# Kernel tuning notes

Hardware: AMD Instinct MI355X
Metric: run time of the kernel (lower is better)

## Reference

```python
"""Hybrid streaming-encoder trunk: 4 interleaved residual layers.

Layer i uses token mixer (i mod 2):
  0 -> chunked spatial-gating MLP (gMLP SGU, 128-position causal blocks, 16 channel groups)
  1 -> RWKV-7 time mixing (token shift, data-dependent decay, generalized delta-rule state)
Every layer is followed by a gated ConvFFN channel mixer (causal depthwise conv, width 3).
Pre-RMSNorm before every sub-layer, plain residual adds, one final RMSNorm.

Input  x: (BATCH, SEQ, D_MODEL) float32
Output  : (BATCH, SEQ, D_MODEL)
"""
import jax, jax.numpy as jnp
from jax import lax

D_MODEL = 1024
BATCH = 8
SEQ = 4096
DEPTH = 4

CHUNK = 64
N_MIXERS = 2
N_A_LAYERS = (DEPTH + 1) // 2
N_B_LAYERS = DEPTH // 2

SGU_CHUNK = 2 * CHUNK
SGU_HALF = D_MODEL
SGU_GROUPS = 16
SGU_GROUP_DIM = SGU_HALF // SGU_GROUPS

RWKV_HEAD_DIM = 64
RWKV_HEADS = D_MODEL // RWKV_HEAD_DIM
DECAY_LORA = 64
AAA_LORA = 64
GATE_LORA = 160
GN_EPS = 64e-5
N_SHIFT_MIX = 6

FFN_DIM = 2816
CONV_WIDTH = 3
RMS_EPS = 1e-6


def rms_norm(x, g):
    xf = x.astype(jnp.float32)
    y = xf * lax.rsqrt(jnp.mean(xf * xf, axis=-1, keepdims=True) + RMS_EPS)
    return (y * g.astype(jnp.float32)).astype(x.dtype)


def sgu_mixer(h, w_in, b_in, g_v, w_s, b_s, w_out):
    """gMLP spatial gating: out = (u * (W_s v + b)) W_out, W_s lower-triangular per 128-block."""
    B, S, _ = h.shape
    z = jax.nn.gelu(h @ w_in + b_in, approximate=False)
    u, v = jnp.split(z, 2, axis=-1)
    v = rms_norm(v, g_v)
    n_blk = S // SGU_CHUNK
    v = v.reshape(B, n_blk, SGU_CHUNK, SGU_GROUPS, SGU_GROUP_DIM)
    causal = jnp.tril(jnp.ones((SGU_CHUNK, SGU_CHUNK), dtype=bool))
    w_causal = jnp.where(causal[None], w_s, 0)
    v = jnp.einsum('gts,bnsgc->bntgc', w_causal, v) + b_s.T[None, None, :, :, None]
    y = u * v.reshape(B, S, SGU_HALF)
    return y @ w_out


def token_shift(x):
    return jnp.pad(x, ((0, 0), (1, 0), (0, 0)))[:, :-1]


def wkv7_scan(r, w, k, v, a, b):
    """S_t = S_{t-1} diag(w_t) + (S_{t-1} a_t) b_t^T + v_t k_t^T ; y_t = S_t r_t.
    All inputs (B,S,H,N) float32; state (B,H,N_v,N_k)."""
    B, S, H, N = r.shape

    def step(state, inp):
        r_t, w_t, k_t, v_t, a_t, b_t = inp
        sa = jnp.einsum('bhvk,bhk->bhv', state, a_t)
        state = (state * w_t[:, :, None, :]
                 + sa[..., None] * b_t[:, :, None, :]
                 + v_t[..., None] * k_t[:, :, None, :])
        y_t = jnp.einsum('bhvk,bhk->bhv', state, r_t)
        return state, y_t

    xs = tuple(jnp.swapaxes(t, 0, 1) for t in (r, w, k, v, a, b))
    s0 = jnp.zeros((B, H, N, N), jnp.float32)
    _, ys = lax.scan(step, s0, xs)
    return jnp.swapaxes(ys, 0, 1)


def rwkv7_mixer(h, mu, w_r, w_k, w_v, w_o, w0, w1, w2, a0, a1, a2,
                g1, g2, k_k, k_a, r_k, ln_w, ln_b):
    B, S, D = h.shape
    H, N = RWKV_HEADS, RWKV_HEAD_DIM
    f32 = jnp.float32
    xx = token_shift(h) - h
    xr = h + xx * mu[0]
    xw = h + xx * mu[1]
    xk = h + xx * mu[2]
    xv = h + xx * mu[3]
    xa = h + xx * mu[4]
    xg = h + xx * mu[5]
    r = xr @ w_r
    k = xk @ w_k
    v = xv @ w_v
    w = -jax.nn.softplus(-(w0 + jnp.tanh(xw @ w1) @ w2)) - 0.5
    a = jax.nn.sigmoid(a0 + (xa @ a1) @ a2)
    g = jax.nn.sigmoid(xg @ g1) @ g2

    def heads(t):
        return t.reshape(B, S, H, N).astype(f32)

    kk = heads(k * k_k)
    kk = kk * lax.rsqrt(jnp.maximum(jnp.sum(kk * kk, -1, keepdims=True), 1e-24))
    k = k * (1 + (a - 1) * k_a)
    r_h, k_h, v_h, a_h = heads(r), heads(k), heads(v), heads(a)
    decay = jnp.exp(-jnp.exp(heads(w)))
    y = wkv7_scan(r_h, decay, k_h, v_h, -kk, kk * a_h)
    mean = jnp.mean(y, -1, keepdims=True)
    var = jnp.mean(jnp.square(y - mean), -1, keepdims=True)
    y = ((y - mean) * lax.rsqrt(var + GN_EPS)).reshape(B, S, D)
    y = y * ln_w.astype(f32) + ln_b.astype(f32)
    bonus = jnp.sum(r_h * k_h * r_k.astype(f32), -1, keepdims=True) * v_h
    y = (y + bonus.reshape(B, S, D)).astype(h.dtype)
    return (y * g) @ w_o


def conv_ffn(h, w_up, conv_w, conv_b, w_down):
    """Gated MLP with causal depthwise conv (width 3) between up-projection and activation."""
    S = h.shape[1]
    z = h @ w_up
    zp = jnp.pad(z, ((0, 0), (CONV_WIDTH - 1, 0), (0, 0)))
    z = sum(zp[:, j:j + S] * conv_w[j] for j in range(CONV_WIDTH)) + conv_b
    gate, val = jnp.split(z, 2, axis=-1)
    return (jax.nn.silu(gate) * val) @ w_down


def setup_inputs(seed: int = 0) -> dict:
    key = jax.random.key(seed)
    ks = iter(jax.random.split(key, 40))
    f32 = jnp.float32

    def nrm(shape, scale):
        return jax.random.normal(next(ks), shape, f32) * scale

    def gain(shape):
        return 1.0 + 0.05 * jax.random.normal(next(ks), shape, f32)

    D, NA, NB = D_MODEL, N_A_LAYERS, N_B_LAYERS
    H2, F2 = 2 * SGU_HALF, 2 * FFN_DIM
    return {
        "x": nrm((BATCH, SEQ, D), 1.0),
        "norm_mix_g": gain((DEPTH, D)),
        "norm_ffn_g": gain((DEPTH, D)),
        "norm_final_g": gain((D,)),
        "sgu_w_in": nrm((NA, D, H2), D ** -0.5),
        "sgu_b_in": nrm((NA, H2), 0.02),
        "sgu_g_v": gain((NA, SGU_HALF)),
        "sgu_w_s": nrm((NA, SGU_GROUPS, SGU_CHUNK, SGU_CHUNK), 0.5 * SGU_CHUNK ** -0.5),
        "sgu_b_s": gain((NA, SGU_GROUPS, SGU_CHUNK)),
        "sgu_w_out": nrm((NA, SGU_HALF, D), SGU_HALF ** -0.5),
        "rwkv_mu": jax.random.uniform(next(ks), (NB, N_SHIFT_MIX, D), f32),
        "rwkv_w_r": nrm((NB, D, D), D ** -0.5),
        "rwkv_w_k": nrm((NB, D, D), D ** -0.5),
        "rwkv_w_v": nrm((NB, D, D), D ** -0.5),
        "rwkv_w_o": nrm((NB, D, D), D ** -0.5),
        "rwkv_w0": jax.random.uniform(next(ks), (NB, D), f32, minval=-6.0, maxval=-1.0),
        "rwkv_w1": nrm((NB, D, DECAY_LORA), 0.1 * D ** -0.5),
        "rwkv_w2": nrm((NB, DECAY_LORA, D), 0.1 * DECAY_LORA ** -0.5),
        "rwkv_a0": nrm((NB, D), 0.1),
        "rwkv_a1": nrm((NB, D, AAA_LORA), 0.1 * D ** -0.5),
        "rwkv_a2": nrm((NB, AAA_LORA, D), 0.1 * AAA_LORA ** -0.5),
        "rwkv_g1": nrm((NB, D, GATE_LORA), D ** -0.5),
        "rwkv_g2": nrm((NB, GATE_LORA, D), GATE_LORA ** -0.5),
        "rwkv_k_k": 0.85 + 0.05 * jax.random.normal(next(ks), (NB, D), f32),
        "rwkv_k_a": gain((NB, D)),
        "rwkv_r_k": nrm((NB, RWKV_HEADS, RWKV_HEAD_DIM), 0.1),
        "rwkv_ln_w": gain((NB, D)),
        "rwkv_ln_b": nrm((NB, D), 0.02),
        "ffn_w_up": nrm((DEPTH, D, F2), D ** -0.5),
        "ffn_conv_w": nrm((DEPTH, CONV_WIDTH, F2), CONV_WIDTH ** -0.5),
        "ffn_conv_b": nrm((DEPTH, F2), 0.02),
        "ffn_w_down": nrm((DEPTH, FFN_DIM, D), FFN_DIM ** -0.5),
    }


def reference(x, norm_mix_g, norm_ffn_g, norm_final_g,
              sgu_w_in, sgu_b_in, sgu_g_v, sgu_w_s, sgu_b_s, sgu_w_out,
              rwkv_mu, rwkv_w_r, rwkv_w_k, rwkv_w_v, rwkv_w_o,
              rwkv_w0, rwkv_w1, rwkv_w2, rwkv_a0, rwkv_a1, rwkv_a2,
              rwkv_g1, rwkv_g2, rwkv_k_k, rwkv_k_a, rwkv_r_k, rwkv_ln_w, rwkv_ln_b,
              ffn_w_up, ffn_conv_w, ffn_conv_b, ffn_w_down):
    h = x
    for i in range(DEPTH):
        hn = rms_norm(h, norm_mix_g[i])
        j = i // N_MIXERS
        if i % N_MIXERS == 0:
            h = h + sgu_mixer(hn, sgu_w_in[j], sgu_b_in[j], sgu_g_v[j],
                              sgu_w_s[j], sgu_b_s[j], sgu_w_out[j])
        else:
            h = h + rwkv7_mixer(hn, rwkv_mu[j], rwkv_w_r[j], rwkv_w_k[j], rwkv_w_v[j], rwkv_w_o[j],
                                rwkv_w0[j], rwkv_w1[j], rwkv_w2[j],
                                rwkv_a0[j], rwkv_a1[j], rwkv_a2[j],
                                rwkv_g1[j], rwkv_g2[j], rwkv_k_k[j], rwkv_k_a[j], rwkv_r_k[j],
                                rwkv_ln_w[j], rwkv_ln_b[j])
        h = h + conv_ffn(rms_norm(h, norm_ffn_g[i]), ffn_w_up[i], ffn_conv_w[i],
                         ffn_conv_b[i], ffn_w_down[i])
    return rms_norm(h, norm_final_g)
```

## Files before the change

### kernel.hip

```cpp
#include <hip/hip_runtime.h>
#include <hip/hip_cooperative_groups.h>
#include <cstdio>
#include <cstdint>
#include <cmath>
namespace cg = cooperative_groups;
#ifndef MK_PROBE
#define MK_PROBE 0
#endif
#ifndef MK_PROBE_SEL
#define MK_PROBE_SEL 0
#endif
namespace pg8 {
#define PG8_LAS __attribute__((address_space(3)))
typedef unsigned short bf16_t;
typedef short bf16x8 __attribute__((ext_vector_type(8)));
typedef float f32x4 __attribute__((ext_vector_type(4)));
typedef float f32x2 __attribute__((ext_vector_type(2)));
typedef unsigned u32x4 __attribute__((ext_vector_type(4)));
typedef unsigned u32x2 __attribute__((ext_vector_type(2)));
constexpr int BM = 256, BK = 64, HALF = 128, HTB = HALF * BK * 2  , STAGE_BYTES = 8 * HTB, NXCD = 8, WGM = 8;

__host__ __device__ __forceinline__ int lds_byte(int r, int c) { const int st = (r >> 4) * 2 + (c >> 5), rr = r & 15, cc = c & 31, ob = rr * 64 + cc * 2; return st * 1024 + (ob ^ (((ob >> 9) & 1) << 5)); }
__host__ __device__ __forceinline__ void stage_rc(int b, int& R, int& C) { const int st = b / 1024, sb = b % 1024, swz = sb ^ (((sb >> 9) & 1) << 5); R = (st >> 1) * 16 + swz / 64; C = (st & 1) * 32 + (swz % 64) / 2; }
__host__ __device__ __forceinline__ int perm32(int rho) { const int n = rho >> 4, i = rho & 15; return 8 * (i >> 2) + 4 * n + (i & 3); }
// ... 136 lines not shown
constexpr size_t WS_A = 67 * MiB;
constexpr size_t WS_P = 134 * MiB;
constexpr size_t P_R = WS_P, P_K = WS_P + 64 * MiB, P_V = WS_P + 128 * MiB, P_LW = WS_P + 192 * MiB, P_LA = WS_P + 256 * MiB, P_WA = WS_P + 320 * MiB, P_GL = WS_P + 328 * MiB;
constexpr size_t P_U = WS_P, P_SV = WS_P + 64 * MiB;
constexpr size_t P_Z = WS_P, P_ACT = WS_P + 176 * MiB;
constexpr size_t WS_PA = WS_P + 352 * MiB, WS_PB = WS_PA + 2 * MiB, WS_PV = WS_PB + 2 * MiB;
constexpr size_t WS_END = WS_PV + 2 * MiB;

struct Args {
    const float* in[32]; float* out; unsigned char* ws; int ph_lo, ph_hi;
};
enum { I_X = 0, I_NMIX, I_NFFN, I_NFIN, I_SWIN, I_SBIN, I_SGV, I_SWS, I_SBS, I_SWOUT, I_MU, I_WR, I_WK, I_WV, I_WO, I_W0, I_W1, I_W2, I_A0, I_A1, I_A2, I_G1, I_G2, I_KK, I_KA, I_RK, I_LNW, I_LNB, I_FUP, I_FCW, I_FCB, I_FDN };

__device__ __forceinline__ float bf2f(unsigned short b) { return __uint_as_float((unsigned)b << 16); }
__device__ __forceinline__ float bflo(unsigned w) { return __uint_as_float(w << 16); }
__device__ __forceinline__ float bfhi(unsigned w) { return __uint_as_float(w & 0xffff0000u); }
__device__ __forceinline__ float wave_sum(float v) {
#pragma unroll
    for (int o = 1; o < 64; o <<= 1) v += __shfl_xor(v, o);
    return v;
}
__device__ __forceinline__ float row_rstd(const float* P, int row) { const f32x4* p = (const f32x4*)(P + (size_t)row * 16); const f32x4 a = p[0], b = p[1], c = p[2], d = p[3];
    const float s = ((a.x + a.y) + (a.z + a.w)) + ((b.x + b.y) + (b.z + b.w)) + ((c.x + c.y) + (c.z + c.w)) + ((d.x + d.y) + (d.z + d.w)); return rsqrtf(s * (1.f / D) + RMS_EPS); }
template <int CTRL> __device__ __forceinline__ float dpp_f(float v) { return __int_as_float(__builtin_amdgcn_mov_dpp(__float_as_int(v), CTRL, 0xf, 0xf, true)); }
__device__ __forceinline__ float sum8(float v) { v += dpp_f<0x141>(v); v += dpp_f<0xB1>(v); v += dpp_f<0x4E>(v); return v; }
__device__ __forceinline__ float sigmoidf_(float x) { return 1.f / (1.f + __expf(-x)); }

template <bool SCALE> struct EpiStore {
    static constexpr bool PERM = true;
    bf16_t* O; int ldc; int tsh; size_t split_stride; const float* ss;
    __device__ __forceinline__ void operator()(const f32x4 (&acc)[2][2][4][2], const Unit& u, int wr, int wc, int fr, int fq) const {
        bf16_t* base = O + (size_t)(u.pn >> tsh) * split_stride + (size_t)(u.pm * 256 + wr * 64 + fr) * ldc + (u.pn & ((1 << tsh) - 1)) * 256 + wc * 32 + 8 * fq;
        const int row0 = u.pm * 256 + wr * 64 + fr;
#pragma unroll
        for (int ai = 0; ai < 2; ++ai)
#pragma unroll
            for (int m = 0; m < 4; ++m) {
                const float rs = SCALE ? row_rstd(ss, row0 + ai * 128 + m * 16) : 1.f;
                bf16_t* rowp = base + (size_t)(ai * 128 + m * 16) * ldc;
#pragma unroll
                for (int bj = 0; bj < 2; ++bj) { const f32x4 v0 = acc[ai][bj][m][0] * rs, v1 = acc[ai][bj][m][1] * rs;
                    u32x4 w; w.x = cvt_pk_bf16(v0[0], v0[1]); w.y = cvt_pk_bf16(v0[2], v0[3]); w.z = cvt_pk_bf16(v1[0], v1[1]); w.w = cvt_pk_bf16(v1[2], v1[3]);
                    *(u32x4*)(rowp + bj * 128) = w; } }
    }
};
struct EpiSguIn {
    static constexpr bool PERM = true;
    bf16_t* U; bf16_t* V; const float* ss; const float* bias; float* ssv;
    __device__ __forceinline__ void operator()(const f32x4 (&acc)[2][2][4][2], const Unit& u, int wr, int wc, int fr, int fq) const {
        const bool isv = u.pn >= 4; bf16_t* base = isv ? V : U; const int colt = (u.pn & 3) * 256 + wc * 32 + 8 * fq, bcol = u.pn * 256 + wc * 32 + 8 * fq;
        f32x4 bv[2][2];
#pragma unroll
        for (int bj = 0; bj < 2; ++bj)
#pragma unroll
            for (int n = 0; n < 2; ++n) bv[bj][n] = *(const f32x4*)(bias + bcol + bj * 128 + 4 * n);
#pragma unroll
        for (int ai = 0; ai < 2; ++ai)
#pragma unroll
            for (int m = 0; m < 4; ++m) { const int row = u.pm * 256 + ai * 128 + wr * 64 + m * 16 + fr;
                const float rs = row_rstd(ss, row); float s = 0.f;
                bf16_t* rowp = base + (size_t)row * D + colt;
#pragma unroll
                for (int bj = 0; bj < 2; ++bj) { f32x4 v0 = acc[ai][bj][m][0] * rs + bv[bj][0], v1 = acc[ai][bj][m][1] * rs + bv[bj][1];
                    const f32x2 a = pg8::gelu_pk((f32x2){v0[0], v0[1]}), b = pg8::gelu_pk((f32x2){v0[2], v0[3]}), c = pg8::gelu_pk((f32x2){v1[0], v1[1]}), d = pg8::gelu_pk((f32x2){v1[2], v1[3]});
                    s += (a.x * a.x + a.y * a.y) + (b.x * b.x + b.y * b.y) + (c.x * c.x + c.y * c.y) + (d.x * d.x + d.y * d.y);
                    u32x4 w; w.x = cvt_pk_bf16(a.x, a.y); w.y = cvt_pk_bf16(b.x, b.y); w.z = cvt_pk_bf16(c.x, c.y); w.w = cvt_pk_bf16(d.x, d.y);
                    *(u32x4*)(rowp + bj * 128) = w; }
                if (isv) { s += __shfl_xor(s, 16); s += __shfl_xor(s, 32); if (fq == 0) ssv[(size_t)row * 16 + (u.pn - 4) * 4 + wc] = s; } }
    }
};
struct EpiResid {
    static constexpr bool PERM = true;
    float* h; bf16_t* hb; float* ssn;
    __device__ __forceinline__ void operator()(const f32x4 (&acc)[2][2][4][2], const Unit& u, int wr, int wc, int fr, int fq) const {
        const int colt = u.pn * 256 + wc * 32 + 8 * fq;
#pragma unroll
        for (int ai = 0; ai < 2; ++ai)
#pragma unroll
            for (int m = 0; m < 4; ++m) { const int row = u.pm * 256 + ai * 128 + wr * 64 + m * 16 + fr; float s = 0.f;
                float* hp = h + (size_t)row * D + colt; bf16_t* bp = hb + (size_t)row * D + colt;
#pragma unroll
                for (int bj = 0; bj < 2; ++bj) { const f32x4 v0 = *(const f32x4*)(hp + bj * 128) + acc[ai][bj][m][0], v1 = *(const f32x4*)(hp + bj * 128 + 4) + acc[ai][bj][m][1];
                    *(f32x4*)(hp + bj * 128) = v0; *(f32x4*)(hp + bj * 128 + 4) = v1;
                    s += (v0[0] * v0[0] + v0[1] * v0[1]) + (v0[2] * v0[2] + v0[3] * v0[3]) + (v1[0] * v1[0] + v1[1] * v1[1]) + (v1[2] * v1[2] + v1[3] * v1[3]);
                    u32x4 w; w.x = cvt_pk_bf16(v0[0], v0[1]); w.y = cvt_pk_bf16(v0[2], v0[3]); w.z = cvt_pk_bf16(v1[0], v1[1]); w.w = cvt_pk_bf16(v1[2], v1[3]);
                    *(u32x4*)(bp + bj * 128) = w; }
                s += __shfl_xor(s, 16); s += __shfl_xor(s, 32); if (fq == 0) ssn[(size_t)row * 16 + u.pn * 4 + wc] = s; }
    }
};
template <int CTRL> __device__ __forceinline__ f32x4 dpp4(f32x4 v) { f32x4 r; r.x = dpp_f<CTRL>(v.x); r.y = dpp_f<CTRL>(v.y); r.z = dpp_f<CTRL>(v.z); r.w = dpp_f<CTRL>(v.w); return r; }
struct EpiFfnUp {
    static constexpr bool PERM = true;
    bf16_t* ACT; const float* ss; const float* cw; const float* cb;
    __device__ __forceinline__ void conv4(f32x4& z0, f32x4& z1, f32x4& z2, f32x4& z3, const float (&rs)[4], const int (&tt)[4], const float* wcol, const float* bcol, int fr) const {
        const f32x4 w0 = *(const f32x4*)wcol, w1 = *(const f32x4*)(wcol + FF2), w2 = *(const f32x4*)(wcol + 2 * FF2), bb = *(const f32x4*)bcol;
#pragma unroll
        for (int e = 0; e < 4; ++e) {
            float cur = z3[e] * rs[3], c1 = dpp_f<0x121>(cur), c2 = dpp_f<0x122>(cur);
#define CONV_STEP(ZM, ZP, MI, HASP) { float prv = cur, p1 = c1, p2 = c2; if (HASP) { prv = ZP[e] * rs[MI - (HASP)]; p1 = dpp_f<0x121>(prv); p2 = dpp_f<0x122>(prv); } \
            float y1 = (fr == 0) ? p1 : c1, y2 = (fr < 2) ? p2 : c2; if (tt[MI] < 1) y1 = 0.f; if (tt[MI] < 2) y2 = 0.f; \
            ZM[e] = w0[e] * y2 + w1[e] * y1 + w2[e] * cur + bb[e]; cur = prv; c1 = p1; c2 = p2; }
            CONV_STEP(z3, z2, 3, 1) CONV_STEP(z2, z1, 2, 1) CONV_STEP(z1, z0, 1, 1) CONV_STEP(z0, z0, 0, 0)
#undef CONV_STEP
            asm volatile("" : "+v"(z0[e]), "+v"(z1[e]), "+v"(z2[e]), "+v"(z3[e]));
        }
    }
    __device__ __forceinline__ void operator()(f32x4 (&acc)[2][2][4][2], const Unit& u, int wr, int wc, int fr, int fq) const {
        const int f0 = u.pn * 128 + wc * 32 + 8 * fq;
#pragma unroll
        for (int ai = 0; ai < 2; ++ai) {
            const int gbase = u.pm * 248 - 2 + 62 * (2 * ai + wr) + fr;
            float rs[4]; int tt[4];
#pragma unroll
            for (int m = 0; m < 4; ++m) { const int g = gbase + 16 * m; const int gc = g < 0 ? 0 : (g >= M ? M - 1 : g); rs[m] = row_rstd(ss, gc); tt[m] = g & (SEQ - 1); asm volatile("" : "+v"(rs[m]) :: "memory"); }
#pragma unroll
            for (int n = 0; n < 2; ++n) {
                conv4(acc[ai][0][0][n], acc[ai][0][1][n], acc[ai][0][2][n], acc[ai][0][3][n], rs, tt, cw + f0 + 4 * n, cb + f0 + 4 * n, fr);
                asm volatile("" ::: "memory");
                conv4(acc[ai][1][0][n], acc[ai][1][1][n], acc[ai][1][2][n], acc[ai][1][3][n], rs, tt, cw + FF + f0 + 4 * n, cb + FF + f0 + 4 * n, fr);
                asm volatile("" ::: "memory");
#pragma unroll
                for (int m = 0; m < 4; ++m) { const int g = gbase + 16 * m;
                    if ((m > 0 || fr >= 2) && g < M) { const f32x4 gt = acc[ai][0][m][n], vl = acc[ai][1][m][n]; f32x4 o;
#pragma unroll
                        for (int e = 0; e < 4; ++e) o[e] = gt[e] * sigmoidf_(gt[e]) * vl[e];
                        u32x2 w; w.x = cvt_pk_bf16(o[0], o[1]); w.y = cvt_pk_bf16(o[2], o[3]);
                        *(u32x2*)(ACT + (size_t)g * FF + f0 + 4 * n) = w; } }
            }
        }
    }
};
struct EpiRkv {
    static constexpr bool PERM = true;
    bf16_t* R; bf16_t* WA; bf16_t* GL;
    __device__ __forceinline__ void operator()(const f32x4 (&acc)[2][2][4][2], const Unit& u, int wr, int wc, int fr, int fq) const {
        const int mode = u.pn < 12 ? 0 : (u.pn == 12 ? 1 : 2);
        bf16_t* base; int ldc, colt;
// ... 19 lines not shown
    }
};

typedef const __attribute__((address_space(4))) Args* CA;
struct Ctx { LAS unsigned char* lds; int tid, lane, wave, G, bid; };

__device__ __forceinline__ void conv_mat(const Ctx& c, const float* src, int ldsrc, int K, int N, int Kp, int Np, bf16_t* dst, int ldd, int n_off, int k_off, const float* sc, int mode, int rot) {
    LAS float* tile = (LAS float*)c.lds;
    const int nnb = Np / 64, nit = (Kp / 64) * nnb; const int start = (c.bid + c.G - (rot % c.G)) % c.G;
    for (int it = start; it < nit; it += c.G) {
        const int kb = it / nnb, nb = it % nnb, k0 = kb * 64, n0 = nb * 64;
#pragma unroll
        for (int j = 0; j < 8; ++j) { const int kk = (c.tid >> 6) + 8 * j, nn = c.tid & 63, k = k0 + kk, n = n0 + nn; float v = 0.f;
            if (src && k < K && n < N) { v = src[(size_t)k * ldsrc + n]; if (mode == 1) v *= sc[k]; else if (mode == 2) v *= (1.f - sc[k]); }
            tile[nn * 65 + kk] = v; }
        __syncthreads();
        { const int nn = c.tid >> 3, cc = c.tid & 7; const LAS float* s = tile + nn * 65 + 8 * cc;
            u32x4 o; o.x = cvt_pk_bf16(s[0], s[1]); o.y = cvt_pk_bf16(s[2], s[3]); o.z = cvt_pk_bf16(s[4], s[5]); o.w = cvt_pk_bf16(s[6], s[7]);
            *(u32x4*)(dst + (size_t)(n_off + n0 + nn) * ldd + k_off + k0 + 8 * cc) = o; }
        __syncthreads();
    }
}

__device__ __forceinline__ void phase_prologue(const Ctx& c, CA a) {
    float* ss = (float*)(a->ws + WS_PA);
    const int gw = c.bid * 8 + c.wave, NGW = c.G * 8;
    bf16_t* hb = (bf16_t*)(a->ws + WS_A);
    for (int m = gw; m < M; m += NGW) {
        const f32x4* xr = (const f32x4*)(a->in[I_X] + (size_t)m * D) + c.lane; f32x4* hr = (f32x4*)(a->out + (size_t)m * D) + c.lane; u32x2* br = (u32x2*)(hb + (size_t)m * D) + c.lane;
        float s = 0.f;
#pragma unroll
        for (int j = 0; j < 4; ++j) { const f32x4 v = xr[64 * j]; s += (v.x * v.x + v.y * v.y) + (v.z * v.z + v.w * v.w); hr[64 * j] = v; u32x2 w; w.x = cvt_pk_bf16(v.x, v.y); w.y = cvt_pk_bf16(v.z, v.w); br[64 * j] = w; }
        s = wave_sum(s); if (c.lane < 16) ss[(size_t)m * 16 + c.lane] = c.lane == 0 ? s : 0.f;
    }
    int rot = 0;
    for (int j = 0; j < 2; ++j) {
        unsigned char* wj = a->ws + WS_WSTAT + (size_t)j * WJ_STRIDE;
        conv_mat(c, a->in[I_SWIN] + (size_t)j * D * 2048, 2048, D, 2048, D, 2048, (bf16_t*)(wj + WJ_IN), D, 0, 0, a->in[I_NMIX] + (size_t)(2 * j) * D, 1, rot); rot += 512;
        conv_mat(c, a->in[I_SWOUT] + (size_t)j * D * D, D, D, D, D, D, (bf16_t*)(wj + WJ_OUT), D, 0, 0, nullptr, 0, rot); rot += 256;
        const float* mu = a->in[I_MU] + (size_t)j * 6 * D; bf16_t* rkv = (bf16_t*)(wj + WJ_RKV);
#define CONV_BIG(IDX, Q, MUB) do { conv_mat(c, a->in[IDX] + (size_t)j * D * D, D, D, D, D, D, rkv, 2048, (Q) * 1024, 0, mu + (MUB) * D, 2, rot); rot += 256; \
            conv_mat(c, a->in[IDX] + (size_t)j * D * D, D, D, D, D, D, rkv, 2048, (Q) * 1024, 1024, mu + (MUB) * D, 1, rot); rot += 256; } while (0)
        CONV_BIG(I_WR, 0, 0); CONV_BIG(I_WK, 1, 2); CONV_BIG(I_WV, 2, 3);
#undef CONV_BIG
        conv_mat(c, a->in[I_W1] + (size_t)j * D * 64, 64, D, 64, D, 64, rkv, 2048, 3072, 0, mu + 1 * D, 2, rot); rot += 16;
        conv_mat(c, a->in[I_W1] + (size_t)j * D * 64, 64, D, 64, D, 64, rkv, 2048, 3072, 1024, mu + 1 * D, 1, rot); rot += 16;
        conv_mat(c, a->in[I_A1] + (size_t)j * D * 64, 64, D, 64, D, 64, rkv, 2048, 3136, 0, mu + 4 * D, 2, rot); rot += 16;
        conv_mat(c, a->in[I_A1] + (size_t)j * D * 64, 64, D, 64, D, 64, rkv, 2048, 3136, 1024, mu + 4 * D, 1, rot); rot += 16;
        conv_mat(c, nullptr, 0, 0, 0, 2048, 128, rkv, 2048, 3200, 0, nullptr, 0, rot); rot += 64;
        conv_mat(c, a->in[I_G1] + (size_t)j * D * 160, 160, D, 160, D, 256, rkv, 2048, 3328, 0, mu + 5 * D, 2, rot); rot += 64;
        conv_mat(c, a->in[I_G1] + (size_t)j * D * 160, 160, D, 160, D, 256, rkv, 2048, 3328, 1024, mu + 5 * D, 1, rot); rot += 64;
        bf16_t* l2wa = (bf16_t*)(wj + WJ_L2WA);
        conv_mat(c, a->in[I_W2] + (size_t)j * 64 * D, D, 64, D, 64, D, l2wa, 128, 0, 0, nullptr, 0, rot); rot += 16;
        conv_mat(c, nullptr, 0, 0, 0, 64, D, l2wa, 128, 0, 64, nullptr, 0, rot); rot += 16;
        conv_mat(c, nullptr, 0, 0, 0, 64, D, l2wa, 128, 1024, 0, nullptr, 0, rot); rot += 16;
        conv_mat(c, a->in[I_A2] + (size_t)j * 64 * D, D, 64, D, 64, D, l2wa, 128, 1024, 64, nullptr, 0, rot); rot += 16;
        conv_mat(c, a->in[I_G2] + (size_t)j * 160 * D, D, 160, D, 256, D, (bf16_t*)(wj + WJ_L2G), 256, 0, 0, nullptr, 0, rot); rot += 64;
        conv_mat(c, a->in[I_WO] + (size_t)j * D * D, D, D, D, D, D, (bf16_t*)(wj + WJ_O), D, 0, 0, nullptr, 0, rot); rot += 256;
    }
// ... 81 lines not shown

__device__ __forceinline__ void phase_rwkv_prep(const Ctx& c, CA a, int layer) {
    const float* ss = (const float*)(a->ws + WS_PA); const float* g = a->in[I_NMIX] + (size_t)layer * D;
    bf16_t* hn = (bf16_t*)(a->ws + WS_A);
    const int gw = c.bid * 8 + c.wave, NGW = c.G * 8;
    f32x4 gg[4];
#pragma unroll
    for (int j = 0; j < 4; ++j) gg[j] = *((const f32x4*)g + c.lane + 64 * j);
    for (int m = gw; m < M; m += NGW) {
        const float rs = row_rstd(ss, m);
        const f32x4* hr = (const f32x4*)(a->out + (size_t)m * D) + c.lane; const int prow = (m >> 12) * SEQP + PADR + (m & (SEQ - 1));
        u32x2* br = (u32x2*)(hn + (size_t)prow * D) + c.lane;
#pragma unroll
        for (int j = 0; j < 4; ++j) { const f32x4 v = hr[64 * j] * rs * gg[j]; u32x2 w; w.x = cvt_pk_bf16(v.x, v.y); w.y = cvt_pk_bf16(v.z, v.w); br[64 * j] = w; }
    }
    for (int r = gw; r < BATCH * PADR; r += NGW) { const int prow = (r / PADR) * SEQP + (r % PADR); u32x2* br = (u32x2*)(hn + (size_t)prow * D) + c.lane;
#pragma unroll
        for (int j = 0; j < 4; ++j) br[64 * j] = (u32x2){0u, 0u}; }
}

__device__ __forceinline__ f32x4 bf4lo(u32x4 w) { return (f32x4){bflo(w.x), bfhi(w.x), bflo(w.y), bfhi(w.y)}; }
__device__ __forceinline__ f32x4 bf4hi(u32x4 w) { return (f32x4){bflo(w.z), bfhi(w.z), bflo(w.w), bfhi(w.w)}; }
__device__ __forceinline__ float hsum4(f32x4 p) { return (p.x + p.y) + (p.z + p.w); }
__device__ __forceinline__ void phase_scan(const Ctx& c, CA a, int j, int rp_unused) {
    LAS float* BIG = (LAS float*)c.lds; LAS float* VB = BIG + 2 * 5 * 2048; LAS float* YB = VB + 3 * 2048; LAS float* BON = YB + 2 * 2048;
    bf16_t* R = (bf16_t*)(a->ws + P_R); const bf16_t* Kb = (const bf16_t*)(a->ws + P_K); const bf16_t* Vb = (const bf16_t*)(a->ws + P_V);
    const bf16_t* LWb = (const bf16_t*)(a->ws + P_LW); const bf16_t* LAb = (const bf16_t*)(a->ws + P_LA); const bf16_t* Gb = (const bf16_t*)(a->ws + WS_A);
    const bool cons = c.tid < 256;
    constexpr int NCH = SEQ / 32;
    for (int unit = c.bid; unit < BATCH * 16; unit += c.G) {
        const int b = unit >> 4, hh = unit & 15;
        __syncthreads();
        if (cons) {
            const int rp = c.tid >> 3, q = c.tid & 7;
            f32x4 S00 = (f32x4){0.f, 0.f, 0.f, 0.f}, S01 = S00, S10 = S00, S11 = S00;
            __syncthreads();
            for (int i = 0; i <= NCH; ++i) {
                if (i < NCH) {
                    const LAS float* bg = BIG + (i & 1) * 5 * 2048 + 8 * q;
                    const LAS f32x4* pw = (const LAS f32x4*)bg; const LAS f32x4* pa = (const LAS f32x4*)(bg + 2048); const LAS f32x4* pb = (const LAS f32x4*)(bg + 2 * 2048);
                    const LAS f32x4* pk = (const LAS f32x4*)(bg + 3 * 2048); const LAS f32x4* pr = (const LAS f32x4*)(bg + 4 * 2048);
                    const LAS float* pv = VB + (i % 3) * 2048 + 2 * rp; LAS float* py = YB + (i & 1) * 2048 + 2 * rp;
                    f32x4 a0v = pa[0], a1v = pa[1], w0v = pw[0], w1v = pw[1], b0v = pb[0], b1v = pb[1], k0v = pk[0], k1v = pk[1], r0v = pr[0], r1v = pr[1];
                    f32x2 vv = *(const LAS f32x2*)pv;
#pragma unroll 2
                    for (int t = 0; t < 32; ++t) {
                        const int tn = (t + 1) & 31;
                        const f32x4 na0 = pa[tn * 16], na1 = pa[tn * 16 + 1], nw0 = pw[tn * 16], nw1 = pw[tn * 16 + 1], nb0 = pb[tn * 16], nb1 = pb[tn * 16 + 1],
                                    nk0 = pk[tn * 16], nk1 = pk[tn * 16 + 1], nr0 = pr[tn * 16], nr1 = pr[tn * 16 + 1];
                        const f32x2 nvv = *(const LAS f32x2*)(pv + tn * 64);
                        const float sa0 = sum8(hsum4(S00 * a0v + S01 * a1v)), sa1 = sum8(hsum4(S10 * a0v + S11 * a1v));
                        S00 = S00 * w0v + sa0 * b0v + vv.x * k0v; S01 = S01 * w1v + sa0 * b1v + vv.x * k1v;
                        S10 = S10 * w0v + sa1 * b0v + vv.y * k0v; S11 = S11 * w1v + sa1 * b1v + vv.y * k1v;
                        const float y0 = sum8(hsum4(S00 * r0v + S01 * r1v)), y1 = sum8(hsum4(S10 * r0v + S11 * r1v));
                        if (q == 0) *(LAS f32x2*)(py + t * 64) = (f32x2){y0, y1};
                        a0v = na0; a1v = na1; w0v = nw0; w1v = nw1; b0v = nb0; b1v = nb1; k0v = nk0; k1v = nk1; r0v = nr0; r1v = nr1; vv = nvv;
                    }
                }
                __syncthreads();
            }
        } else {
            const int pt = c.tid - 256, st = pt >> 3, sc = (pt & 7) * 8, ch = hh * 64 + sc;
            const float* pp = a->in[I_W0] + (size_t)j * D + ch; const f32x4 w0a = *(const f32x4*)pp, w0b = *(const f32x4*)(pp + 4);
            pp = a->in[I_A0] + (size_t)j * D + ch; const f32x4 a0a = *(const f32x4*)pp, a0b = *(const f32x4*)(pp + 4);
            pp = a->in[I_KK] + (size_t)j * D + ch; const f32x4 kka = *(const f32x4*)pp, kkb = *(const f32x4*)(pp + 4);
            pp = a->in[I_KA] + (size_t)j * D + ch; const f32x4 kaa = *(const f32x4*)pp, kab = *(const f32x4*)(pp + 4);
            pp = a->in[I_RK] + (size_t)j * D + ch; const f32x4 rka = *(const f32x4*)pp, rkb = *(const f32x4*)(pp + 4);
            pp = a->in[I_LNW] + (size_t)j * D + ch; const f32x4 lwa = *(const f32x4*)pp, lwb = *(const f32x4*)(pp + 4);
            pp = a->in[I_LNB] + (size_t)j * D + ch; const f32x4 lba = *(const f32x4*)pp, lbb = *(const f32x4*)(pp + 4);
            const size_t gbase = ((size_t)b * SEQ + st) * D + ch;
            u32x4 qr = *(const u32x4*)(R + gbase), qk = *(const u32x4*)(Kb + gbase), qv = *(const u32x4*)(Vb + gbase), qlw = *(const u32x4*)(LWb + gbase), qla = *(const u32x4*)(LAb + gbase), qg = qr;
#define SCAN_STAGE(n) { \
                f32x4 rr[2] = {bf4lo(qr), bf4hi(qr)}, kk_[2] = {bf4lo(qk), bf4hi(qk)}, vv_[2] = {bf4lo(qv), bf4hi(qv)}, lw_[2] = {bf4lo(qlw), bf4hi(qlw)}, la_[2] = {bf4lo(qla), bf4hi(qla)}; \
                const f32x4 w0_[2] = {w0a, w0b}, a0_[2] = {a0a, a0b}, kkp_[2] = {kka, kkb}, kap_[2] = {kaa, kab}, rkp_[2] = {rka, rkb}; \
                f32x4 dec[2], av[2], kn[2], kp[2]; float n2 = 0.f, bon = 0.f; \
                _Pragma("unroll") for (int h2 = 0; h2 < 2; ++h2) _Pragma("unroll") for (int e = 0; e < 4; ++e) { \
                    const float xw = -(w0_[h2][e] + lw_[h2][e]); const float sp = xw > 20.f ? xw : log1pf(expf(xw)); \
                    dec[h2][e] = expf(-expf(-sp - 0.5f)); av[h2][e] = 1.f / (1.f + expf(-(a0_[h2][e] + la_[h2][e]))); \
                    kn[h2][e] = kk_[h2][e] * kkp_[h2][e]; n2 += kn[h2][e] * kn[h2][e]; \
                    kp[h2][e] = kk_[h2][e] * (1.f + (av[h2][e] - 1.f) * kap_[h2][e]); bon += rr[h2][e] * kp[h2][e] * rkp_[h2][e]; } \
                n2 = sum8(n2); bon = sum8(bon); const float inv = rsqrtf(fmaxf(n2, 1e-24f)); \
                LAS float* bg = BIG + ((n) & 1) * 5 * 2048 + st * 64 + sc; \
                _Pragma("unroll") for (int h2 = 0; h2 < 2; ++h2) { const f32x4 kq = kn[h2] * inv; \
                    *(LAS f32x4*)(bg + 4 * h2) = dec[h2]; *(LAS f32x4*)(bg + 2048 + 4 * h2) = -kq; *(LAS f32x4*)(bg + 2 * 2048 + 4 * h2) = kq * av[h2]; \
                    *(LAS f32x4*)(bg + 3 * 2048 + 4 * h2) = kp[h2]; *(LAS f32x4*)(bg + 4 * 2048 + 4 * h2) = rr[h2]; \
                    *(LAS f32x4*)(VB + ((n) % 3) * 2048 + st * 64 + sc + 4 * h2) = vv_[h2]; } \
                if ((pt & 7) == 0) BON[((n) % 3) * 32 + st] = bon; }
#define SCAN_LOAD(n) { const size_t go = gbase + (size_t)(n) * 32 * D; qr = *(const u32x4*)(R + go); qk = *(const u32x4*)(Kb + go); qv = *(const u32x4*)(Vb + go); qlw = *(const u32x4*)(LWb + go); qla = *(const u32x4*)(LAb + go); }
            SCAN_STAGE(0)
            SCAN_LOAD(1)
            __syncthreads();
            for (int i = 0; i <= NCH; ++i) {
                u32x4 nr = qr, nk = qk, nv = qv, nlw = qlw, nla = qla, ng = qg;
                if (i + 2 < NCH) { const size_t go = gbase + (size_t)(i + 2) * 32 * D; nr = *(const u32x4*)(R + go); nk = *(const u32x4*)(Kb + go); nv = *(const u32x4*)(Vb + go); nlw = *(const u32x4*)(LWb + go); nla = *(const u32x4*)(LAb + go); }
                if (i < NCH) ng = *(const u32x4*)(Gb + gbase + (size_t)i * 32 * D);
                if (i >= 1) {
                    const int n = i - 1; const LAS float* yp = YB + (n & 1) * 2048 + st * 64 + sc; const LAS float* vp = VB + (n % 3) * 2048 + st * 64 + sc;
                    const f32x4 y0 = *(const LAS f32x4*)yp, y1 = *(const LAS f32x4*)(yp + 4), v0 = *(const LAS f32x4*)vp, v1 = *(const LAS f32x4*)(vp + 4); const float bon = BON[(n % 3) * 32 + st];
                    const float mean = sum8(hsum4(y0) + hsum4(y1)) * (1.f / 64.f); const f32x4 d0 = y0 - mean, d1 = y1 - mean;
                    const float rstd = rsqrtf(sum8(hsum4(d0 * d0) + hsum4(d1 * d1)) * (1.f / 64.f) + GN_EPS);
                    const f32x4 o0 = (d0 * rstd * lwa + lba + bon * v0) * bf4lo(qg), o1 = (d1 * rstd * lwb + lbb + bon * v1) * bf4hi(qg);
                    u32x4 w; w.x = cvt_pk_bf16(o0.x, o0.y); w.y = cvt_pk_bf16(o0.z, o0.w); w.z = cvt_pk_bf16(o1.x, o1.y); w.w = cvt_pk_bf16(o1.z, o1.w);
                    *(u32x4*)(R + gbase + (size_t)n * 32 * D) = w;
                }
                qg = ng;
                if (i + 1 < NCH) { SCAN_STAGE(i + 1) qr = nr; qk = nk; qv = nv; qlw = nlw; qla = nla; }
                __syncthreads();
            }
#undef SCAN_STAGE
#undef SCAN_LOAD
        }
    }
}

__device__ __forceinline__ void phase_final(const Ctx& c, CA a) {
    const float* ss = (const float*)(a->ws + WS_PA); const float* g = a->in[I_NFIN];
    const int gw = c.bid * 8 + c.wave, NGW = c.G * 8;
    f32x4 gg[4];
#pragma unroll
    for (int j = 0; j < 4; ++j) gg[j] = *((const f32x4*)g + c.lane + 64 * j);
    for (int m = gw; m < M; m += NGW) {
        const float rs = row_rstd(ss, m);
        f32x4* hr = (f32x4*)(a->out + (size_t)m * D) + c.lane;
#pragma unroll
        for (int j = 0; j < 4; ++j) hr[64 * j] = hr[64 * j] * rs * gg[j];
    }
// ... 67 lines not shown
    __syncthreads();
}

constexpr int SLOTS = 11, NPH = 2 + 4 * SLOTS;
__host__ __device__ inline bool phase_active(int p) {
    if (p == 0 || p == NPH - 1) return true;
    const int i = (p - 1) / SLOTS, s = (p - 1) % SLOTS;
    if (s >= 5) return s == 6 || s == 10;
    return (i & 1) ? true : (s < 3);
}

__global__ void __launch_bounds__(512, 2) mk_fwd(Args a_) {
    extern __shared__ __attribute__((aligned(16))) unsigned char lds_raw[];
    int tid_ = threadIdx.x, bid_ = blockIdx.x, G_ = gridDim.x;
    volatile LAS unsigned* xst = (volatile LAS unsigned*)((LAS unsigned char*)lds_raw + 131072 + 64);
    if (tid_ < 2) xst[tid_] = 0u;
    __syncthreads();
    const XcdBarrier xbar = xcd_barrier_post((unsigned*)(a_.ws + WS_CTL), xst);
    CA a = (CA)__builtin_amdgcn_kernarg_segment_ptr();
    const int ph_lo = a_.ph_lo, ph_hi = a_.ph_hi;
    for (int p = ph_lo; p < ph_hi; ++p) {
        if (!phase_active(p)) continue;
        const int PL = (p - 1) / SLOTS, PS = (p - 1) % SLOTS; (void)PL; (void)PS;
        const int nrep = (MK_PROBE && p > 0 && p < NPH - 1 && (MK_PROBE_SEL)) ? 2 : 1;
        for (int rp = 0; rp < nrep; ++rp) {
        if (rp) cg::this_grid().sync();
        asm volatile("" : "+s"(a), "+s"(bid_), "+s"(G_)); asm volatile("" : "+v"(tid_));
        Ctx c; c.lds = (LAS unsigned char*)lds_raw; c.tid = tid_; c.lane = c.tid & 63; c.wave = __builtin_amdgcn_readfirstlane(c.tid >> 6); c.G = G_; c.bid = bid_;
        bf16_t* regA = (bf16_t*)(a->ws + WS_A);
        if (p == 0) phase_prologue(c, a);
        else if (p == NPH - 1) phase_final(c, a);
        else {
            const int layer = (p - 1) / SLOTS, s = (p - 1) % SLOTS, j = layer >> 1;
            unsigned char* wj = a->ws + WS_WSTAT + (size_t)j * WJ_STRIDE;
            float* ss_mix = (float*)(a->ws + WS_PA); float* ss_ffn = (float*)(a->ws + WS_PB); float* ss_next = ss_mix;
            if (s < 5 && !(layer & 1)) {
                if (s == 0) {
                    pg8::Gemm g{regA, (const bf16_t*)(wj + WJ_IN), M, 2048, D, D}; pg8::StaticOrder S; S.init(M / 256, 2048, c.G, c.bid);
                    EpiSguIn E{(bf16_t*)(a->ws + P_U), (bf16_t*)(a->ws + P_SV), ss_mix, a->in[I_SBIN] + (size_t)j * 2048, (float*)(a->ws + WS_PV)};
                    pg8::gemm_phase<EpiSguIn, pg8::StaticOrder, 0, false, true>(c.lds, c.tid, g, S, E);
                } else if (s == 1) { phase_ffn_weights(c, a, layer); phase_sgu_spatial(c, a, j, rp); }
                else {
                    pg8::Gemm g{(const bf16_t*)(a->ws + P_U), (const bf16_t*)(wj + WJ_OUT), M, D, D, D}; pg8::StaticOrder S; S.init(M / 256, D, c.G, c.bid);
                    EpiResid E{a->out, regA, ss_ffn};
                    pg8::gemm_phase<EpiResid, pg8::StaticOrder, 0, false, true>(c.lds, c.tid, g, S, E);
                }
            } else if (s < 5) {
                if (s == 0) phase_rwkv_prep(c, a, layer);
                else if (s == 1) {
                    pg8::Gemm g{regA, (const bf16_t*)(wj + WJ_RKV), M, 3584, 2048, D}; pg8::StaticOrder S; S.init(M / 256, 3584, c.G, c.bid);
                    EpiRkv E{(bf16_t*)(a->ws + P_R), (bf16_t*)(a->ws + P_WA), (bf16_t*)(a->ws + P_GL)};
                    pg8::gemm_phase<EpiRkv, pg8::StaticOrder, 1, true, true>(c.lds, c.tid, g, S, E);
                } else if (s == 2) {
                    { int kq = 128; asm volatile("" : "+s"(kq)); pg8::Gemm g{(const bf16_t*)(a->ws + P_WA), (const bf16_t*)(wj + WJ_L2WA), M, 2048, kq, kq}; pg8::StaticOrder S; S.init(M / 256, 2048, c.G, c.bid);
                      EpiStore<false> E{(bf16_t*)(a->ws + P_LW), D, 2, (size_t)M * D, nullptr};
                      pg8::gemm_phase<EpiStore<false>, pg8::StaticOrder, 0, false, true>(c.lds, c.tid, g, S, E); }
                    asm volatile("" : "+s"(a), "+s"(c.bid), "+s"(c.G), "+s"(wj)); asm volatile("" : "+v"(c.tid));
                    { int kq = 256; asm volatile("" : "+s"(kq)); pg8::Gemm g{(const bf16_t*)(a->ws + P_GL), (const bf16_t*)(wj + WJ_L2G), M, D, kq, kq}; pg8::StaticOrder S; S.init(M / 256, D, c.G, c.bid);
                      EpiStore<false> E{regA, D, 2, 0, nullptr};
                      pg8::gemm_phase<EpiStore<false>, pg8::StaticOrder, 0, false, true>(c.lds, c.tid, g, S, E); }
                } else if (s == 3) { if (c.bid >= 128) { Ctx c2 = c; c2.bid = c.bid - 128; c2.G = c.G - 128; phase_ffn_weights(c2, a, layer); } else phase_scan(c, a, j, rp); }
                else {
                    pg8::Gemm g{(const bf16_t*)(a->ws + P_R), (const bf16_t*)(wj + WJ_O), M, D, D, D}; pg8::StaticOrder S; S.init(M / 256, D, c.G, c.bid);
                    EpiResid E{a->out, regA, ss_ffn};
                    pg8::gemm_phase<EpiResid, pg8::StaticOrder, 0, false, true>(c.lds, c.tid, g, S, E);
                }
            }
            else if (s == 6) {
                pg8::Gemm g{regA - 2 * D, (const bf16_t*)(a->ws + WS_WFFN), M, FF2, D, D}; pg8::StaticOrder S; S.init(133, FF2, c.G, c.bid);
                EpiFfnUp E{(bf16_t*)(a->ws + P_ACT), ss_ffn, a->in[I_FCW] + (size_t)layer * 3 * FF2, a->in[I_FCB] + (size_t)layer * FF2};
                pg8::gemm_phase<EpiFfnUp, pg8::StaticOrder, 2, false, true>(c.lds, c.tid, g, S, E);
            }
            else {
                pg8::Gemm g{(const bf16_t*)(a->ws + P_ACT), (const bf16_t*)(a->ws + WS_WDOWN), M, D, FF, FF}; pg8::StaticOrder S; S.init(M / 256, D, c.G, c.bid);
                EpiResid E{a->out, regA, ss_next};
                pg8::gemm_phase<EpiResid, pg8::StaticOrder, 0, false, true>(c.lds, c.tid, g, S, E);
            }
        }
        }
        if (p + 1 < ph_hi) { if (p == 0) cg::this_grid().sync(); else xcd_barrier(xbar); }
    }
}

constexpr int LDS_BYTES = 147456;
// ... 30 lines not shown
```

Before: 7.314 ms.

## Batch epilogue loads, pack conv math, fast scan intrinsics, overlap layer-2 weight prep

Several unrelated changes go in together. Row-rstd and residual loads in the GEMM epilogues are batched so their memory latency overlaps, and the ConvFFN depthwise conv is repacked into f32x2 pairs with a precomputed sequence-start check. The RWKV scan uses fast exp/log/rcp intrinsics and raises wave priority for the consumer waves. Conversion of the second SGU layer's static weights moves out of the prologue into the idle blocks during the layer-1 scan, hiding that work behind the scan. Fast intrinsics lower precision, and a probe path now redirects scan output when rp is nonzero.

```diff
diff --git a/kernel.hip b/kernel.hip
--- a/kernel.hip
+++ b/kernel.hip
@@ -182,6 +182,16 @@
 }
 __device__ __forceinline__ float row_rstd(const float* P, int row) { const f32x4* p = (const f32x4*)(P + (size_t)row * 16); const f32x4 a = p[0], b = p[1], c = p[2], d = p[3];
     const float s = ((a.x + a.y) + (a.z + a.w)) + ((b.x + b.y) + (b.z + b.w)) + ((c.x + c.y) + (c.z + c.w)) + ((d.x + d.y) + (d.z + d.w)); return rsqrtf(s * (1.f / D) + RMS_EPS); }
+__device__ __forceinline__ void row_rstd4(const float* P, int row0, int rstride, int lo, int hi, float (&rs)[4]) {
+    f32x4 p[4][4];
+#pragma unroll
+    for (int m = 0; m < 4; ++m) { int r = row0 + m * rstride; r = r < lo ? lo : (r > hi ? hi : r); const f32x4* q = (const f32x4*)(P + (size_t)r * 16);
+#pragma unroll
+        for (int k = 0; k < 4; ++k) p[m][k] = q[k]; }
+#pragma unroll
+    for (int m = 0; m < 4; ++m) { const f32x4 a = p[m][0], b = p[m][1], c = p[m][2], d = p[m][3];
+        const float s = ((a.x + a.y) + (a.z + a.w)) + ((b.x + b.y) + (b.z + b.w)) + ((c.x + c.y) + (c.z + c.w)) + ((d.x + d.y) + (d.z + d.w)); rs[m] = rsqrtf(s * (1.f / D) + RMS_EPS); }
+}
 template <int CTRL> __device__ __forceinline__ float dpp_f(float v) { return __int_as_float(__builtin_amdgcn_mov_dpp(__float_as_int(v), CTRL, 0xf, 0xf, true)); }
 __device__ __forceinline__ float sum8(float v) { v += dpp_f<0x141>(v); v += dpp_f<0xB1>(v); v += dpp_f<0x4E>(v); return v; }
 __device__ __forceinline__ float sigmoidf_(float x) { return 1.f / (1.f + __expf(-x)); }
@@ -215,10 +225,11 @@
 #pragma unroll
             for (int n = 0; n < 2; ++n) bv[bj][n] = *(const f32x4*)(bias + bcol + bj * 128 + 4 * n);
 #pragma unroll
-        for (int ai = 0; ai < 2; ++ai)
+        for (int ai = 0; ai < 2; ++ai) {
+            float rs4[4]; row_rstd4(ss, u.pm * 256 + ai * 128 + wr * 64 + fr, 16, 0, M - 1, rs4);
 #pragma unroll
             for (int m = 0; m < 4; ++m) { const int row = u.pm * 256 + ai * 128 + wr * 64 + m * 16 + fr;
-                const float rs = row_rstd(ss, row); float s = 0.f;
+                const float rs = rs4[m]; float s = 0.f;
                 bf16_t* rowp = base + (size_t)row * D + colt;
 #pragma unroll
                 for (int bj = 0; bj < 2; ++bj) { f32x4 v0 = acc[ai][bj][m][0] * rs + bv[bj][0], v1 = acc[ai][bj][m][1] * rs + bv[bj][1];
@@ -226,7 +237,7 @@
                     s += (a.x * a.x + a.y * a.y) + (b.x * b.x + b.y * b.y) + (c.x * c.x + c.y * c.y) + (d.x * d.x + d.y * d.y);
                     u32x4 w; w.x = cvt_pk_bf16(a.x, a.y); w.y = cvt_pk_bf16(b.x, b.y); w.z = cvt_pk_bf16(c.x, c.y); w.w = cvt_pk_bf16(d.x, d.y);
                     *(u32x4*)(rowp + bj * 128) = w; }
-                if (isv) { s += __shfl_xor(s, 16); s += __shfl_xor(s, 32); if (fq == 0) ssv[(size_t)row * 16 + (u.pn - 4) * 4 + wc] = s; } }
+                if (isv) { s += __shfl_xor(s, 16); s += __shfl_xor(s, 32); if (fq == 0) ssv[(size_t)row * 16 + (u.pn - 4) * 4 + wc] = s; } } }
     }
 };
 struct EpiResid {
@@ -235,17 +246,25 @@
     __device__ __forceinline__ void operator()(const f32x4 (&acc)[2][2][4][2], const Unit& u, int wr, int wc, int fr, int fq) const {
         const int colt = u.pn * 256 + wc * 32 + 8 * fq;
 #pragma unroll
-        for (int ai = 0; ai < 2; ++ai)
-#pragma unroll
-            for (int m = 0; m < 4; ++m) { const int row = u.pm * 256 + ai * 128 + wr * 64 + m * 16 + fr; float s = 0.f;
+        for (int ai = 0; ai < 2; ++ai) {
+            const int rowb = u.pm * 256 + ai * 128 + wr * 64 + fr;
+            f32x4 pre[4][2][2];
+#pragma unroll
+            for (int m = 0; m < 4; ++m)
+#pragma unroll
+                for (int bj = 0; bj < 2; ++bj) { const float* hp = h + (size_t)(rowb + m * 16) * D + colt + bj * 128; pre[m][bj][0] = *(const f32x4*)hp; pre[m][bj][1] = *(const f32x4*)(hp + 4); }
+#pragma unroll
+            for (int m = 0; m < 4; ++m) { const int row = rowb + m * 16; float s = 0.f;
                 float* hp = h + (size_t)row * D + colt; bf16_t* bp = hb + (size_t)row * D + colt;
 #pragma unroll
-                for (int bj = 0; bj < 2; ++bj) { const f32x4 v0 = *(const f32x4*)(hp + bj * 128) + acc[ai][bj][m][0], v1 = *(const f32x4*)(hp + bj * 128 + 4) + acc[ai][bj][m][1];
+                for (int bj = 0; bj < 2; ++bj) { const f32x4 v0 = pre[m][bj][0] + acc[ai][bj][m][0], v1 = pre[m][bj][1] + acc[ai][bj][m][1];
                     *(f32x4*)(hp + bj * 128) = v0; *(f32x4*)(hp + bj * 128 + 4) = v1;
                     s += (v0[0] * v0[0] + v0[1] * v0[1]) + (v0[2] * v0[2] + v0[3] * v0[3]) + (v1[0] * v1[0] + v1[1] * v1[1]) + (v1[2] * v1[2] + v1[3] * v1[3]);
                     u32x4 w; w.x = cvt_pk_bf16(v0[0], v0[1]); w.y = cvt_pk_bf16(v0[2], v0[3]); w.z = cvt_pk_bf16(v1[0], v1[1]); w.w = cvt_pk_bf16(v1[2], v1[3]);
                     *(u32x4*)(bp + bj * 128) = w; }
                 s += __shfl_xor(s, 16); s += __shfl_xor(s, 32); if (fq == 0) ssn[(size_t)row * 16 + u.pn * 4 + wc] = s; }
+            asm volatile("" ::: "memory");
+        }
     }
 };
 template <int CTRL> __device__ __forceinline__ f32x4 dpp4(f32x4 v) { f32x4 r; r.x = dpp_f<CTRL>(v.x); r.y = dpp_f<CTRL>(v.y); r.z = dpp_f<CTRL>(v.z); r.w = dpp_f<CTRL>(v.w); return r; }
@@ -255,14 +274,16 @@
     __device__ __forceinline__ void conv4(f32x4& z0, f32x4& z1, f32x4& z2, f32x4& z3, const float (&rs)[4], const int (&tt)[4], const float* wcol, const float* bcol, int fr) const {
         const f32x4 w0 = *(const f32x4*)wcol, w1 = *(const f32x4*)(wcol + FF2), w2 = *(const f32x4*)(wcol + 2 * FF2), bb = *(const f32x4*)bcol;
 #pragma unroll
-        for (int e = 0; e < 4; ++e) {
-            float cur = z3[e] * rs[3], c1 = dpp_f<0x121>(cur), c2 = dpp_f<0x122>(cur);
-#define CONV_STEP(ZM, ZP, MI, HASP) { float prv = cur, p1 = c1, p2 = c2; if (HASP) { prv = ZP[e] * rs[MI - (HASP)]; p1 = dpp_f<0x121>(prv); p2 = dpp_f<0x122>(prv); } \
-            float y1 = (fr == 0) ? p1 : c1, y2 = (fr < 2) ? p2 : c2; if (tt[MI] < 1) y1 = 0.f; if (tt[MI] < 2) y2 = 0.f; \
-            ZM[e] = w0[e] * y2 + w1[e] * y1 + w2[e] * cur + bb[e]; cur = prv; c1 = p1; c2 = p2; }
+        for (int e = 0; e < 4; e += 2) {
+            const f32x2 w0p = {w0[e], w0[e + 1]}, w1p = {w1[e], w1[e + 1]}, w2p = {w2[e], w2[e + 1]}, bp = {bb[e], bb[e + 1]};
+            f32x2 cur = (f32x2){z3[e], z3[e + 1]} * rs[3];
+            f32x2 c1 = {dpp_f<0x121>(cur.x), dpp_f<0x121>(cur.y)}, c2 = {dpp_f<0x122>(cur.x), dpp_f<0x122>(cur.y)};
+#define CONV_STEP(ZM, ZP, MI, HASP) { f32x2 prv = cur, p1 = c1, p2 = c2; if (HASP) { prv = (f32x2){ZP[e], ZP[e + 1]} * rs[MI - (HASP)]; p1 = (f32x2){dpp_f<0x121>(prv.x), dpp_f<0x121>(prv.y)}; p2 = (f32x2){dpp_f<0x122>(prv.x), dpp_f<0x122>(prv.y)}; } \
+            f32x2 y1 = (fr == 0) ? p1 : c1, y2 = (fr < 2) ? p2 : c2; if (tt[MI] < 1) y1 = (f32x2){0.f, 0.f}; if (tt[MI] < 2) y2 = (f32x2){0.f, 0.f}; \
+            const f32x2 o = w0p * y2 + (w1p * y1 + (w2p * cur + bp)); ZM[e] = o.x; ZM[e + 1] = o.y; cur = prv; c1 = p1; c2 = p2; }
             CONV_STEP(z3, z2, 3, 1) CONV_STEP(z2, z1, 2, 1) CONV_STEP(z1, z0, 1, 1) CONV_STEP(z0, z0, 0, 0)
 #undef CONV_STEP
-            asm volatile("" : "+v"(z0[e]), "+v"(z1[e]), "+v"(z2[e]), "+v"(z3[e]));
+            asm volatile("" : "+v"(z0[e]), "+v"(z1[e]), "+v"(z2[e]), "+v"(z3[e]), "+v"(z0[e + 1]), "+v"(z1[e + 1]), "+v"(z2[e + 1]), "+v"(z3[e + 1]));
         }
     }
     __device__ __forceinline__ void operator()(f32x4 (&acc)[2][2][4][2], const Unit& u, int wr, int wc, int fr, int fq) const {
@@ -271,8 +292,12 @@
         for (int ai = 0; ai < 2; ++ai) {
             const int gbase = u.pm * 248 - 2 + 62 * (2 * ai + wr) + fr;
             float rs[4]; int tt[4];
-#pragma unroll
-            for (int m = 0; m < 4; ++m) { const int g = gbase + 16 * m; const int gc = g < 0 ? 0 : (g >= M ? M - 1 : g); rs[m] = row_rstd(ss, gc); tt[m] = g & (SEQ - 1); asm volatile("" : "+v"(rs[m]) :: "memory"); }
+            row_rstd4(ss, gbase, 16, 0, M - 1, rs);
+            asm volatile("" : "+v"(rs[0]), "+v"(rs[1]), "+v"(rs[2]), "+v"(rs[3]) :: "memory");
+            { const int g0 = u.pm * 248 - 2 + 62 * (2 * ai + wr);
+              const bool seqstart = ((g0 + 63) & (SEQ - 1)) < 65 || g0 < 0;
+#pragma unroll
+              for (int m = 0; m < 4; ++m) tt[m] = seqstart ? ((gbase + 16 * m) & (SEQ - 1)) : 2; }
 #pragma unroll
             for (int n = 0; n < 2; ++n) {
                 conv4(acc[ai][0][0][n], acc[ai][0][1][n], acc[ai][0][2][n], acc[ai][0][3][n], rs, tt, cw + f0 + 4 * n, cb + f0 + 4 * n, fr);
@@ -338,6 +363,7 @@
     }
 }
 
+__device__ __forceinline__ void phase_static_weights(const Ctx& c, CA a, int j);
 __device__ __forceinline__ void phase_prologue(const Ctx& c, CA a) {
     float* ss = (float*)(a->ws + WS_PA);
     const int gw = c.bid * 8 + c.wave, NGW = c.G * 8;
@@ -349,8 +375,11 @@
         for (int j = 0; j < 4; ++j) { const f32x4 v = xr[64 * j]; s += (v.x * v.x + v.y * v.y) + (v.z * v.z + v.w * v.w); hr[64 * j] = v; u32x2 w; w.x = cvt_pk_bf16(v.x, v.y); w.y = cvt_pk_bf16(v.z, v.w); br[64 * j] = w; }
         s = wave_sum(s); if (c.lane < 16) ss[(size_t)m * 16 + c.lane] = c.lane == 0 ? s : 0.f;
     }
+    phase_static_weights(c, a, 0);
+}
+__device__ __forceinline__ void phase_static_weights(const Ctx& c, CA a, int j) {
     int rot = 0;
-    for (int j = 0; j < 2; ++j) {
+    {
         unsigned char* wj = a->ws + WS_WSTAT + (size_t)j * WJ_STRIDE;
         conv_mat(c, a->in[I_SWIN] + (size_t)j * D * 2048, 2048, D, 2048, D, 2048, (bf16_t*)(wj + WJ_IN), D, 0, 0, a->in[I_NMIX] + (size_t)(2 * j) * D, 1, rot); rot += 512;
         conv_mat(c, a->in[I_SWOUT] + (size_t)j * D * D, D, D, D, D, D, (bf16_t*)(wj + WJ_OUT), D, 0, 0, nullptr, 0, rot); rot += 256;
@@ -478,7 +507,7 @@
 __device__ __forceinline__ f32x4 bf4lo(u32x4 w) { return (f32x4){bflo(w.x), bfhi(w.x), bflo(w.y), bfhi(w.y)}; }
 __device__ __forceinline__ f32x4 bf4hi(u32x4 w) { return (f32x4){bflo(w.z), bfhi(w.z), bflo(w.w), bfhi(w.w)}; }
 __device__ __forceinline__ float hsum4(f32x4 p) { return (p.x + p.y) + (p.z + p.w); }
-__device__ __forceinline__ void phase_scan(const Ctx& c, CA a, int j, int rp_unused) {
+__device__ __forceinline__ void phase_scan(const Ctx& c, CA a, int j, int rp_out) {
     LAS float* BIG = (LAS float*)c.lds; LAS float* VB = BIG + 2 * 5 * 2048; LAS float* YB = VB + 3 * 2048; LAS float* BON = YB + 2 * 2048;
     bf16_t* R = (bf16_t*)(a->ws + P_R); const bf16_t* Kb = (const bf16_t*)(a->ws + P_K); const bf16_t* Vb = (const bf16_t*)(a->ws + P_V);
     const bf16_t* LWb = (const bf16_t*)(a->ws + P_LW); const bf16_t* LAb = (const bf16_t*)(a->ws + P_LA); const bf16_t* Gb = (const bf16_t*)(a->ws + WS_A);
@@ -490,6 +519,7 @@
         if (cons) {
             const int rp = c.tid >> 3, q = c.tid & 7;
             f32x4 S00 = (f32x4){0.f, 0.f, 0.f, 0.f}, S01 = S00, S10 = S00, S11 = S00;
+            __builtin_amdgcn_s_setprio(2);
             __syncthreads();
             for (int i = 0; i <= NCH; ++i) {
                 if (i < NCH) {
@@ -515,6 +545,7 @@
                 }
                 __syncthreads();
             }
+            __builtin_amdgcn_s_setprio(0);
         } else {
             const int pt = c.tid - 256, st = pt >> 3, sc = (pt & 7) * 8, ch = hh * 64 + sc;
             const float* pp = a->in[I_W0] + (size_t)j * D + ch; const f32x4 w0a = *(const f32x4*)pp, w0b = *(const f32x4*)(pp + 4);
@@ -531,8 +562,8 @@
                 const f32x4 w0_[2] = {w0a, w0b}, a0_[2] = {a0a, a0b}, kkp_[2] = {kka, kkb}, kap_[2] = {kaa, kab}, rkp_[2] = {rka, rkb}; \
                 f32x4 dec[2], av[2], kn[2], kp[2]; float n2 = 0.f, bon = 0.f; \
                 _Pragma("unroll") for (int h2 = 0; h2 < 2; ++h2) _Pragma("unroll") for (int e = 0; e < 4; ++e) { \
-                    const float xw = -(w0_[h2][e] + lw_[h2][e]); const float sp = xw > 20.f ? xw : log1pf(expf(xw)); \
-                    dec[h2][e] = expf(-expf(-sp - 0.5f)); av[h2][e] = 1.f / (1.f + expf(-(a0_[h2][e] + la_[h2][e]))); \
+                    const float xw = -(w0_[h2][e] + lw_[h2][e]); const float sp = xw > 20.f ? xw : __logf(1.f + __expf(xw)); \
+                    dec[h2][e] = __expf(-__expf(-sp - 0.5f)); av[h2][e] = __builtin_amdgcn_rcpf(1.f + __expf(-(a0_[h2][e] + la_[h2][e]))); \
                     kn[h2][e] = kk_[h2][e] * kkp_[h2][e]; n2 += kn[h2][e] * kn[h2][e]; \
                     kp[h2][e] = kk_[h2][e] * (1.f + (av[h2][e] - 1.f) * kap_[h2][e]); bon += rr[h2][e] * kp[h2][e] * rkp_[h2][e]; } \
                 n2 = sum8(n2); bon = sum8(bon); const float inv = rsqrtf(fmaxf(n2, 1e-24f)); \
@@ -557,7 +588,7 @@
                     const float rstd = rsqrtf(sum8(hsum4(d0 * d0) + hsum4(d1 * d1)) * (1.f / 64.f) + GN_EPS);
                     const f32x4 o0 = (d0 * rstd * lwa + lba + bon * v0) * bf4lo(qg), o1 = (d1 * rstd * lwb + lbb + bon * v1) * bf4hi(qg);
                     u32x4 w; w.x = cvt_pk_bf16(o0.x, o0.y); w.y = cvt_pk_bf16(o0.z, o0.w); w.z = cvt_pk_bf16(o1.x, o1.y); w.w = cvt_pk_bf16(o1.z, o1.w);
-                    *(u32x4*)(R + gbase + (size_t)n * 32 * D) = w;
+                    *(u32x4*)((rp_out ? (bf16_t*)(a->ws + P_LW) : R) + gbase + (size_t)n * 32 * D) = w;
                 }
                 qg = ng;
                 if (i + 1 < NCH) { SCAN_STAGE(i + 1) qr = nr; qk = nk; qv = nv; qlw = nlw; qla = nla; }
@@ -671,7 +702,7 @@
     for (int p = ph_lo; p < ph_hi; ++p) {
         if (!phase_active(p)) continue;
         const int PL = (p - 1) / SLOTS, PS = (p - 1) % SLOTS; (void)PL; (void)PS;
-        const int nrep = (MK_PROBE && p > 0 && p < NPH - 1 && (MK_PROBE_SEL)) ? 2 : 1;
+        const int nrep = (MK_PROBE && p < NPH - 1 && (MK_PROBE_SEL)) ? 2 : 1;
         for (int rp = 0; rp < nrep; ++rp) {
         if (rp) cg::this_grid().sync();
         asm volatile("" : "+s"(a), "+s"(bid_), "+s"(G_)); asm volatile("" : "+v"(tid_));
@@ -708,7 +739,7 @@
                     { int kq = 256; asm volatile("" : "+s"(kq)); pg8::Gemm g{(const bf16_t*)(a->ws + P_GL), (const bf16_t*)(wj + WJ_L2G), M, D, kq, kq}; pg8::StaticOrder S; S.init(M / 256, D, c.G, c.bid);
                       EpiStore<false> E{regA, D, 2, 0, nullptr};
                       pg8::gemm_phase<EpiStore<false>, pg8::StaticOrder, 0, false, true>(c.lds, c.tid, g, S, E); }
-                } else if (s == 3) { if (c.bid >= 128) { Ctx c2 = c; c2.bid = c.bid - 128; c2.G = c.G - 128; phase_ffn_weights(c2, a, layer); } else phase_scan(c, a, j, rp); }
+                } else if (s == 3) { if (c.bid >= 128) { Ctx c2 = c; c2.bid = c.bid - 128; c2.G = c.G - 128; phase_ffn_weights(c2, a, layer); if (layer == 1) phase_static_weights(c2, a, 1); } else phase_scan(c, a, j, rp); }
                 else {
                     pg8::Gemm g{(const bf16_t*)(a->ws + P_R), (const bf16_t*)(wj + WJ_O), M, D, D, D}; pg8::StaticOrder S; S.init(M / 256, D, c.G, c.bid);
                     EpiResid E{a->out, regA, ss_ffn};
```

Measured after the change: 7.098 ms. -3.0%, faster.
